# Optimization experiments

Hardware: AMD Instinct MI355X
Metric: run time of the kernel (lower is better)

## Reference

```python
"""One post-norm (DeepNorm) hybrid decoder layer with two parallel, gated token-mixer branches.

x: (BATCH, SEQ, D_MODEL) float32 -> returns (BATCH, SEQ, D_MODEL).
Branch A: causal dilated sliding-window attention (LongNet-style mixture of dilations, NoPE),
  three head groups with (window, dilation) = (128,1), (512,4), (2048,16); per head slot the three
  group outputs are combined with weights proportional to their softmax denominators.
Branch B: causal multi-scale pooling mixer (PoolFormer-style: trailing mean minus token) over four
  channel groups with windows 2, 4, 8, 16, then per-group linear map and per-channel scale.
Each branch output is multiplied by its own SiLU gate path (Mamba-block widening), projected to
D_MODEL, merged with per-channel sigmoid gates (Griffin-style), passed through one output
projection, and the residual is x <- LayerNorm(alpha * x + out).
"""
import jax, jax.numpy as jnp
from jax import lax
import numpy as np

D_MODEL = 2048
BATCH = 2
SEQ = 4096
DEPTH = 1

HEAD_DIM = 128
N_HEAD_SLOTS = 8
DILATED_GROUPS = ((128, 1), (512, 4), (2048, 16))
N_GROUPS = len(DILATED_GROUPS)
ATTN_WIDTH = N_HEAD_SLOTS * HEAD_DIM
POOL_WINDOWS = (2, 4, 8, 16)
N_POOL_GROUPS = len(POOL_WINDOWS)
POOL_WIDTH = D_MODEL // 2
POOL_GROUP = POOL_WIDTH // N_POOL_GROUPS
N_BRANCHES = 2
SPLIT_SIZES = (N_GROUPS * ATTN_WIDTH,
               N_GROUPS * ATTN_WIDTH,
               N_GROUPS * ATTN_WIDTH,
               ATTN_WIDTH,
               POOL_WIDTH,
               POOL_WIDTH,
               N_BRANCHES * D_MODEL)
IN_WIDTH = sum(SPLIT_SIZES)
DEEPNORM_ALPHA = (2.0 * DEPTH) ** 0.25
DEEPNORM_BETA = (8.0 * DEPTH) ** -0.25
LN_EPS = 1e-5
NEG_INF = -1e30


def layer_norm(x, gamma, beta):
    xf = x.astype(jnp.float32)
    mu = jnp.mean(xf, axis=-1, keepdims=True)
    var = jnp.mean(jnp.square(xf - mu), axis=-1, keepdims=True)
    y = (xf - mu) * lax.rsqrt(var + LN_EPS) * gamma.astype(jnp.float32) + beta.astype(jnp.float32)
    return y.astype(x.dtype)


def dilated_window_attention(q, k, v, window, dilation):
    """Causal dilated sliding window: query t attends to t, t-d, t-2d, ..., t-window.
    q, k, v: (B, S, H, hd). Returns output (B, S, H, hd) float32 and log-denominator (B, S, H)."""
    B, S, H, hd = q.shape
    steps = window // dilation
    span = steps * dilation
    Sp = -(-S // span) * span
    L = Sp // dilation
    nb = L // steps

    def to_blocks(t):
        t = jnp.pad(t, ((0, 0), (0, Sp - S), (0, 0), (0, 0)))
        t = t.reshape(B, L, dilation, H, hd).transpose(0, 2, 1, 3, 4)
        return t.reshape(B, dilation, nb, steps, H, hd)

    def with_prev(t):
        prev = jnp.pad(t[:, :, :-1], ((0, 0), (0, 0), (1, 0), (0, 0), (0, 0), (0, 0)))
        return jnp.concatenate([prev, t], axis=3)

    qb = to_blocks(q)
    kb = with_prev(to_blocks(k))
    vb = with_prev(to_blocks(v))
    scores = jnp.einsum('brnqhd,brnkhd->brnhqk', qb, kb,
                        preferred_element_type=jnp.float32) * (hd ** -0.5)
    qi = np.arange(steps)[:, None]
    kj = np.arange(2 * steps)[None, :]
    dist = steps + qi - kj
    blk = np.arange(nb)[:, None, None]
    mask = (dist >= 0) & (dist <= steps) & ((blk > 0) | (kj >= steps))[...]
    scores = jnp.where(jnp.asarray(mask)[None, None, :, None], scores, NEG_INF)
    m = jnp.max(scores, axis=-1, keepdims=True)
    e = jnp.exp(scores - m)
    den = jnp.sum(e, axis=-1)
    o = jnp.einsum('brnhqk,brnkhd->brnqhd', e.astype(v.dtype), vb,
                   preferred_element_type=jnp.float32)
    o = o / jnp.transpose(den, (0, 1, 2, 4, 3))[..., None]
    lse = m[..., 0] + jnp.log(den)
    o = o.reshape(B, dilation, L, H, hd).transpose(0, 2, 1, 3, 4).reshape(B, Sp, H, hd)[:, :S]
    lse = jnp.transpose(lse, (0, 1, 2, 4, 3)).reshape(B, dilation, L, H)
    lse = lse.transpose(0, 2, 1, 3).reshape(B, Sp, H)[:, :S]
    return o, lse


def causal_pool_mixer(u, w_pool, pool_scale):
    """u: (B, S, POOL_WIDTH). Per channel group: trailing-window mean minus the token itself,
    then a per-group linear map and per-channel scale."""
    B, S, _ = u.shape
    uf = u.astype(jnp.float32)
    c = jnp.concatenate([jnp.zeros((B, 1, POOL_WIDTH), jnp.float32), jnp.cumsum(uf, axis=1)], axis=1)
    hi = np.arange(1, S + 1)
    outs = []
    for g, w in enumerate(POOL_WINDOWS):
        lo = np.maximum(hi - w, 0)
        cnt = np.minimum(hi, w).astype(np.float32)
        sl = slice(g * POOL_GROUP, (g + 1) * POOL_GROUP)
        window_sum = jnp.take(c[..., sl], hi, axis=1) - jnp.take(c[..., sl], lo, axis=1)
        outs.append(window_sum / jnp.asarray(cnt)[None, :, None] - uf[..., sl])
    p = jnp.stack(outs, axis=2).astype(u.dtype)
    y = jnp.einsum('bsgc,gcd->bsgd', p, w_pool).reshape(B, S, POOL_WIDTH)
    return y * pool_scale


def hybrid_layer(x, w_in, b_gate, w_pool, pool_scale, w_proj_attn, w_proj_pool, w_out, ln_gamma, ln_beta):
    B, S, _ = x.shape
    h = jnp.einsum('bsd,de->bse', x, w_in)
    idx = list(np.cumsum(SPLIT_SIZES)[:-1])
    q, k, v, z_attn, u_pool, z_pool, g_pre = jnp.split(h, idx, axis=-1)
    q = q.reshape(B, S, N_GROUPS, N_HEAD_SLOTS, HEAD_DIM)
    k = k.reshape(B, S, N_GROUPS, N_HEAD_SLOTS, HEAD_DIM)
    v = v.reshape(B, S, N_GROUPS, N_HEAD_SLOTS, HEAD_DIM)
    outs, lses = [], []
    for g, (window, dilation) in enumerate(DILATED_GROUPS):
        o_g, lse_g = dilated_window_attention(q[:, :, g], k[:, :, g], v[:, :, g], window, dilation)
        outs.append(o_g)
        lses.append(lse_g)
    wts = jax.nn.softmax(jnp.stack(lses, axis=0), axis=0)
    o = jnp.sum(wts[..., None] * jnp.stack(outs, axis=0), axis=0).reshape(B, S, ATTN_WIDTH)
    y_attn = o.astype(x.dtype) * jax.nn.silu(z_attn)
    y_pool = causal_pool_mixer(u_pool, w_pool, pool_scale) * jax.nn.silu(z_pool)
    gates = jax.nn.sigmoid((g_pre + b_gate).astype(jnp.float32)).astype(x.dtype)
    g_attn, g_pool = jnp.split(gates, 2, axis=-1)
    merged = g_attn * jnp.einsum('bsc,cd->bsd', y_attn, w_proj_attn) \
        + g_pool * jnp.einsum('bsc,cd->bsd', y_pool, w_proj_pool)
    out = jnp.einsum('bsd,de->bse', merged, w_out)
    return layer_norm(DEEPNORM_ALPHA * x + out, ln_gamma, ln_beta)


def setup_inputs(seed: int = 0) -> dict:
    key = jax.random.key(seed)
    ks = jax.random.split(key, 11)
    f32 = jnp.float32
    x = jax.random.normal(ks[0], (BATCH, SEQ, D_MODEL), f32)
    w_in = jax.random.normal(ks[1], (DEPTH, D_MODEL, IN_WIDTH), f32) * D_MODEL ** -0.5
    b_gate = jax.random.normal(ks[2], (DEPTH, N_BRANCHES * D_MODEL), f32) * 0.02
    w_pool = jax.random.normal(ks[3], (DEPTH, N_POOL_GROUPS, POOL_GROUP, POOL_GROUP), f32) * POOL_GROUP ** -0.5
    pool_scale = 1.0 + 0.02 * jax.random.normal(ks[4], (DEPTH, POOL_WIDTH), f32)
    w_proj_attn = jax.random.normal(ks[5], (DEPTH, ATTN_WIDTH, D_MODEL), f32) * ATTN_WIDTH ** -0.5 * DEEPNORM_BETA
    w_proj_pool = jax.random.normal(ks[6], (DEPTH, POOL_WIDTH, D_MODEL), f32) * POOL_WIDTH ** -0.5 * DEEPNORM_BETA
    w_out = jax.random.normal(ks[7], (DEPTH, D_MODEL, D_MODEL), f32) * D_MODEL ** -0.5 * DEEPNORM_BETA
    ln_gamma = 1.0 + 0.02 * jax.random.normal(ks[8], (DEPTH, D_MODEL), f32)
    ln_beta = 0.02 * jax.random.normal(ks[9], (DEPTH, D_MODEL), f32)
    return {"x": x, "w_in": w_in, "b_gate": b_gate, "w_pool": w_pool, "pool_scale": pool_scale,
            "w_proj_attn": w_proj_attn, "w_proj_pool": w_proj_pool, "w_out": w_out,
            "ln_gamma": ln_gamma, "ln_beta": ln_beta}


def reference(x, w_in, b_gate, w_pool, pool_scale, w_proj_attn, w_proj_pool, w_out, ln_gamma, ln_beta):
    for layer in range(DEPTH):
        x = hybrid_layer(x, w_in[layer], b_gate[layer], w_pool[layer], pool_scale[layer],
                         w_proj_attn[layer], w_proj_pool[layer], w_out[layer],
                         ln_gamma[layer], ln_beta[layer])
    return x
```

## Files before the change

kernel.hip:

```cpp
#include <hip/hip_runtime.h>
#include <hip/hip_cooperative_groups.h>
#include <cstdio>
#include <cstdint>
namespace cg = cooperative_groups;

namespace pg8 {
#define PG8_LAS __attribute__((address_space(3)))
typedef unsigned short bf16_t;
typedef short bf16x8 __attribute__((ext_vector_type(8)));
typedef float f32x4 __attribute__((ext_vector_type(4)));
typedef unsigned u32x4 __attribute__((ext_vector_type(4)));
constexpr int BM = 256, BK = 64, HALF = 128, HTB = HALF * BK * 2  , STAGE_BYTES = 8 * HTB, NXCD = 8, WGM = 8;

__host__ __device__ __forceinline__ int lds_byte(int r, int c) { const int st = (r >> 4) * 2 + (c >> 5), rr = r & 15, cc = c & 31, ob = rr * 64 + cc * 2; return st * 1024 + (ob ^ (((ob >> 9) & 1) << 5)); }
__host__ __device__ __forceinline__ void stage_rc(int b, int& R, int& C) { const int st = b / 1024, sb = b % 1024, swz = sb ^ (((sb >> 9) & 1) << 5); R = (st >> 1) * 16 + swz / 64; C = (st & 1) * 32 + (swz % 64) / 2; }
__host__ __device__ __forceinline__ int perm32(int rho) { const int n = rho >> 4, i = rho & 15; return 8 * (i >> 2) + 4 * n + (i & 3); }

struct Unit { int pm, pn, pk; };
struct Gemm { const bf16_t* A; const bf16_t* Bt; int M, N, K, lda, ldb, a_pn_off, kpart; };

struct StaticOrder {
    int nM, nN, nwg, G, c;
    __host__ __device__ void init(int M, int N, int G_, int c_) { nM = M / BM; nN = N / BM; nwg = nM * nN; G = G_; c = c_; }
    __host__ __device__ bool next(int i, Unit& u) const {
        const long L = (long)i * G + c; if (L >= nwg) return false;
        int wgid = (int)L; { const int q = nwg / NXCD, r = nwg % NXCD, xcd = wgid % NXCD, off = wgid / NXCD; wgid = (xcd < r ? xcd * (q + 1) : r * (q + 1) + (xcd - r) * q) + off; }
        const int nig = WGM * nN, gid = wgid / nig, fm = gid * WGM, gsz = (nM - fm) < WGM ? (nM - fm) : WGM;
        u.pm = fm + ((wgid % nig) % gsz); u.pn = (wgid % nig) / gsz; u.pk = 0; return true;
    }
    __device__ __forceinline__ void a_ready(const Unit&) const {}
    __device__ __forceinline__ void done(const Unit&) const {}
};
struct HalfOrder {
    StaticOrder base;
    __host__ __device__ void init(int M, int N, int G_, int c_) { base.init(M, N, G_, c_); }
    __host__ __device__ bool next(int i, Unit& u) const { if (!base.next(i >> 1, u)) return false; u.pk = i & 1; return true; }
    __device__ __forceinline__ void a_ready(const Unit&) const {}
    __device__ __forceinline__ void done(const Unit&) const {}
};

template <class Epi, class Sched, bool ALIGN_EPI = false, bool SP2 = false>
__device__ __forceinline__ void gemm_phase(PG8_LAS unsigned char* lds, const Gemm g, const Sched& S, const Epi& E) {
    const int tid = threadIdx.x, wid = __builtin_amdgcn_readfirstlane(tid >> 6), lane = tid & 63, wr = wid >> 2, wc = wid & 3, fr = lane & 15, fq = lane >> 4;
    const int K = g.K, nt = K / BK;
    unsigned voffA[2], voffB[2];
#pragma unroll
    for (int i = 0; i < 2; ++i) { int R, C; stage_rc(tid * 16 + i * 8192, R, C); const int Rb = Epi::PERM ? ((R & ~31) + perm32(R & 31)) : R;
        voffA[i] = (unsigned)(R * g.lda + C) * 2u; voffB[i] = (unsigned)(Rb * g.ldb + C) * 2u; }
    const size_t kstep = (size_t)(BK * 2);
    const size_t hstepA = (size_t)HALF * g.lda * 2, hstepB = (size_t)HALF * g.ldb * 2;
    const size_t tstepA = 2 * hstepA, tstepB = 2 * hstepB;
    const unsigned ldsw = (unsigned)wid * 1024u;
    const int aoff = lds_byte(wr * 64 + fr, fq * 8), boff = lds_byte(wc * 32 + fr, fq * 8);
#define PG8_SA(b, h) (((b) * 2 + (h)) * HTB)
#define PG8_SB(b, h) ((4 + (b) * 2 + (h)) * HTB)
#define PG8_STAGE(bufoff, gbase, voff) do { _Pragma("unroll") for (int _i = 0; _i < 2; ++_i) \
        __builtin_amdgcn_global_load_lds((const unsigned*)((const char*)(gbase) + (voff)[_i]), (PG8_LAS unsigned*)(lds + (bufoff) + ldsw + _i * 8192), 16, 0, 0); } while (0)
#define PG8_LDA(dst, b, h) do { _Pragma("unroll") for (int m = 0; m < 4; ++m) _Pragma("unroll") for (int k = 0; k < 2; ++k) dst[m][k] = *(const PG8_LAS bf16x8*)(lds + PG8_SA(b, h) + aoff + m * 2048 + k * 1024); } while (0)
#define PG8_LDB(dst, b, h) do { _Pragma("unroll") for (int n = 0; n < 2; ++n) _Pragma("unroll") for (int k = 0; k < 2; ++k) dst[n][k] = *(const PG8_LAS bf16x8*)(lds + PG8_SB(b, h) + boff + n * 2048 + k * 1024); } while (0)
#define PG8_MMA(ai, bj, At, Bt) do { __builtin_amdgcn_s_setprio(1); _Pragma("unroll") for (int m = 0; m < 4; ++m) _Pragma("unroll") for (int n = 0; n < 2; ++n) _Pragma("unroll") for (int k = 0; k < 2; ++k) \
        acc[ai][bj][m][n] = __builtin_amdgcn_mfma_f32_16x16x32_bf16(Bt[n][k], At[m][k], acc[ai][bj][m][n], 0, 0, 0); __builtin_amdgcn_s_setprio(0); } while (0)
#define PG8_WAIT_V(n) asm volatile("s_waitcnt vmcnt(" #n ")" ::: "memory")
#define PG8_WAIT_L(n) asm volatile("s_waitcnt lgkmcnt(" #n ")" ::: "memory")
#define PG8_BAR __builtin_amdgcn_s_barrier()
#define PG8_SCHED __builtin_amdgcn_sched_barrier(0)
    Unit cur, nxt; int ui = 0;
    if (!S.next(0, cur)) return;
    f32x4 acc[2][2][4][2];
#pragma unroll
    for (int a = 0; a < 2; ++a)
#pragma unroll
        for (int b = 0; b < 2; ++b)
#pragma unroll
            for (int m = 0; m < 4; ++m)
#pragma unroll
                for (int n = 0; n < 2; ++n) acc[a][b][m][n] = (f32x4){0.f, 0.f, 0.f, 0.f};
    bf16x8 At[4][2], B0[2][2], B1[2][2];
    const char* cA = (const char*)g.A + (size_t)cur.pm * tstepA + (size_t)cur.pn * g.a_pn_off + (size_t)cur.pk * g.kpart; const char* cB = (const char*)g.Bt + (size_t)cur.pn * tstepB + (size_t)cur.pk * g.kpart;
    S.a_ready(cur);
    if constexpr (SP2) {
        PG8_STAGE(PG8_SB(0, 0), cB, voffB); PG8_STAGE(PG8_SB(0, 1), cB + hstepB, voffB); PG8_STAGE(PG8_SA(0, 0), cA, voffA); PG8_STAGE(PG8_SA(0, 1), cA + hstepA, voffA);
        if (wr == 1) PG8_BAR;
        PG8_WAIT_V(2); PG8_BAR;
        PG8_STAGE(PG8_SB(1, 0), cB + kstep, voffB); PG8_STAGE(PG8_SA(1, 0), cA + kstep, voffA); PG8_STAGE(PG8_SB(1, 1), cB + hstepB + kstep, voffB);
        PG8_WAIT_V(6); PG8_BAR;
    } else {
        PG8_STAGE(PG8_SB(0, 0), cB, voffB); PG8_STAGE(PG8_SA(0, 0), cA, voffA); PG8_STAGE(PG8_SB(0, 1), cB + hstepB, voffB); PG8_STAGE(PG8_SA(0, 1), cA + hstepA, voffA);
        if (wr == 1) PG8_BAR;
        PG8_WAIT_V(4); PG8_BAR;
        PG8_STAGE(PG8_SB(1, 0), cB + kstep, voffB); PG8_STAGE(PG8_SA(1, 0), cA + kstep, voffA); PG8_STAGE(PG8_SB(1, 1), cB + hstepB + kstep, voffB);
        PG8_WAIT_V(6); PG8_BAR;
    }
    for (;;) {
        const bool has_next = S.next(ui + 1, nxt);
        const char* nA = has_next ? (const char*)g.A + (size_t)nxt.pm * tstepA + (size_t)nxt.pn * g.a_pn_off + (size_t)nxt.pk * g.kpart : cA; const char* nB = has_next ? (const char*)g.Bt + (size_t)nxt.pn * tstepB + (size_t)nxt.pk * g.kpart : cB;
#pragma nounroll
        for (int t = 0; t < nt; t += 2) {
            const bool last = (t == nt - 2);
            const char* a1 = cA + (size_t)(t + 1) * kstep;
            const char* a2 = last ? nA : cA + (size_t)(t + 2) * kstep; const char* b2 = last ? nB : cB + (size_t)(t + 2) * kstep;
            const char* a3 = a2 + kstep; const char* b3 = b2 + kstep;
            if (last && has_next) S.a_ready(nxt);
            if constexpr (SP2) {
            PG8_LDB(B0, 0, 0); PG8_LDB(B1, 0, 1); PG8_SCHED; PG8_LDA(At, 0, 0); PG8_STAGE(PG8_SA(1, 1), a1 + hstepA, voffA);
            PG8_WAIT_V(8); PG8_WAIT_L(0); PG8_BAR; PG8_MMA(0, 0, At, B0); PG8_MMA(0, 1, At, B1); PG8_BAR; PG8_SCHED;
            PG8_LDA(At, 0, 1); PG8_STAGE(PG8_SB(0, 0), b2, voffB); PG8_STAGE(PG8_SB(0, 1), b2 + hstepB, voffB); PG8_STAGE(PG8_SA(0, 0), a2, voffA);
            PG8_WAIT_V(8); PG8_WAIT_L(0); PG8_BAR; PG8_MMA(1, 0, At, B0); PG8_MMA(1, 1, At, B1); PG8_BAR; PG8_SCHED;
            PG8_LDB(B0, 1, 0); PG8_LDB(B1, 1, 1); PG8_SCHED; PG8_LDA(At, 1, 0); PG8_STAGE(PG8_SA(0, 1), a2 + hstepA, voffA);
            PG8_WAIT_V(8); PG8_WAIT_L(0); PG8_BAR; PG8_MMA(0, 0, At, B0); PG8_MMA(0, 1, At, B1); PG8_BAR; PG8_SCHED;
            PG8_LDA(At, 1, 1); PG8_STAGE(PG8_SB(1, 0), b3, voffB); PG8_STAGE(PG8_SB(1, 1), b3 + hstepB, voffB); PG8_STAGE(PG8_SA(1, 0), a3, voffA);
            PG8_WAIT_V(8); PG8_WAIT_L(0); PG8_BAR; PG8_MMA(1, 0, At, B0); PG8_MMA(1, 1, At, B1); PG8_BAR; PG8_SCHED;
            } else {
            PG8_LDB(B0, 0, 0); PG8_SCHED; PG8_LDA(At, 0, 0); PG8_STAGE(PG8_SA(1, 1), a1 + hstepA, voffA);
            PG8_WAIT_L(8); PG8_BAR; PG8_WAIT_L(0); PG8_MMA(0, 0, At, B0); PG8_BAR; PG8_SCHED;
            PG8_LDB(B1, 0, 1); PG8_STAGE(PG8_SB(0, 0), b2, voffB);
            PG8_BAR; PG8_WAIT_L(0); PG8_MMA(0, 1, At, B1); PG8_BAR;
            PG8_LDA(At, 0, 1); PG8_STAGE(PG8_SA(0, 0), a2, voffA);
            PG8_BAR; PG8_WAIT_L(0); PG8_MMA(1, 0, At, B0); PG8_BAR; PG8_SCHED;
            PG8_STAGE(PG8_SB(0, 1), b2 + hstepB, voffB);
            PG8_WAIT_V(6); PG8_BAR; PG8_MMA(1, 1, At, B1); PG8_BAR;
            PG8_LDB(B0, 1, 0); PG8_SCHED; PG8_LDA(At, 1, 0); PG8_STAGE(PG8_SA(0, 1), a2 + hstepA, voffA);
            PG8_WAIT_L(8); PG8_BAR; PG8_WAIT_L(0); PG8_MMA(0, 0, At, B0); PG8_BAR; PG8_SCHED;
            PG8_LDB(B1, 1, 1); PG8_STAGE(PG8_SB(1, 0), b3, voffB);
            PG8_BAR; PG8_WAIT_L(0); PG8_MMA(0, 1, At, B1); PG8_BAR;
            PG8_LDA(At, 1, 1); PG8_STAGE(PG8_SA(1, 0), a3, voffA);
            PG8_BAR; PG8_WAIT_L(0); PG8_MMA(1, 0, At, B0); PG8_BAR; PG8_SCHED;
            PG8_STAGE(PG8_SB(1, 1), b3 + hstepB, voffB);
            PG8_WAIT_V(6); PG8_BAR; PG8_MMA(1, 1, At, B1); PG8_BAR;
            }
        }
        if constexpr (ALIGN_EPI) { if (wr == 0) PG8_BAR; }
        if constexpr (!Epi::AFTER_DRAIN) { E(acc, cur, wr, wc, fr, fq); S.done(cur); }
        if (!has_next) break;
        if (!(Epi::MIDK && cur.pk == 0))
#pragma unroll
        for (int a = 0; a < 2; ++a)
#pragma unroll
            for (int b = 0; b < 2; ++b)
#pragma unroll
                for (int m = 0; m < 4; ++m)
#pragma unroll
                    for (int n = 0; n < 2; ++n) acc[a][b][m][n] = (f32x4){0.f, 0.f, 0.f, 0.f};
        cur = nxt; cA = nA; cB = nB; ++ui;
        if constexpr (ALIGN_EPI) { if (wr == 1) PG8_BAR; }
    }
    PG8_WAIT_V(0);
    if constexpr (!ALIGN_EPI) { if (wr == 0) PG8_BAR; }
    PG8_BAR;
    if constexpr (Epi::AFTER_DRAIN) { E.fused(acc, cur, wr, wc, fr, fq, lds, wid, lane); S.done(cur); }
#undef PG8_SA
#undef PG8_SB
#undef PG8_STAGE
#undef PG8_LDA
#undef PG8_LDB
#undef PG8_MMA
#undef PG8_WAIT_V
#undef PG8_WAIT_L
#undef PG8_BAR
#undef PG8_SCHED
}
}

namespace pg8 {
typedef float f32x2_t __attribute__((ext_vector_type(2))); typedef __bf16 bf16x2_t __attribute__((ext_vector_type(2)));
__device__ __forceinline__ unsigned cvtpk(float lo, float hi) { f32x2_t v = {lo, hi}; bf16x2_t b = __builtin_convertvector(v, bf16x2_t); return __builtin_bit_cast(unsigned, b); }
__device__ __forceinline__ float bf_lo(unsigned w) { return __uint_as_float(w << 16); }
__device__ __forceinline__ float bf_hi(unsigned w) { return __uint_as_float(w & 0xffff0000u); }
__device__ __forceinline__ float sigmoidf_(float v) { return __builtin_amdgcn_rcpf(1.0f + __builtin_amdgcn_exp2f(-1.4426950408889634f * v)); }
__device__ __forceinline__ u32x4 pack8(const f32x4& a, const f32x4& b) { u32x4 w; w.x = cvtpk(a[0], a[1]); w.y = cvtpk(a[2], a[3]); w.z = cvtpk(b[0], b[1]); w.w = cvtpk(b[2], b[3]); return w; }
__device__ __forceinline__ void unpack8(const u32x4& w, f32x4& a, f32x4& b) { a = (f32x4){bf_lo(w.x), bf_hi(w.x), bf_lo(w.y), bf_hi(w.y)}; b = (f32x4){bf_lo(w.z), bf_hi(w.z), bf_lo(w.w), bf_hi(w.w)}; }

constexpr int HW = 16384;
constexpr float QSCALE = 0.08838834764831845f * 1.4426950408889634f;
struct EpiH {
    static constexpr bool PERM = true, AFTER_DRAIN = false, MIDK = false;
    bf16_t* H; const float* b_gate;
    __device__ __forceinline__ void operator()(const f32x4 (&acc)[2][2][4][2], const Unit& u, int wr, int wc, int fr, int fq) const {
        const int colt = u.pn * BM, row0 = u.pm * BM + wr * 64 + fr, col0 = colt + wc * 32 + 8 * fq;
        const int mode = colt < 3072 ? 1 : (colt < 9216 ? 0 : (colt < 10240 ? 2 : (colt < 11264 ? 0 : (colt < 12288 ? 2 : 3))));
        f32x4 bv[2][2];
#pragma unroll
        for (int bj = 0; bj < 2; ++bj)
#pragma unroll
            for (int n = 0; n < 2; ++n) bv[bj][n] = (mode == 3) ? *(const f32x4*)(b_gate + (col0 - 12288) + bj * HALF + 4 * n) : (f32x4){0.f, 0.f, 0.f, 0.f};
#pragma unroll
        for (int ai = 0; ai < 2; ++ai)
#pragma unroll
            for (int m = 0; m < 4; ++m) { bf16_t* rowp = H + (size_t)(row0 + ai * HALF + m * 16) * HW + col0;
#pragma unroll
                for (int bj = 0; bj < 2; ++bj) { f32x4 v0 = acc[ai][bj][m][0], v1 = acc[ai][bj][m][1];
                    if (mode == 1) { v0 = v0 * QSCALE; v1 = v1 * QSCALE; }
                    else if (mode == 2) {
#pragma unroll
                        for (int e = 0; e < 4; ++e) { v0[e] = v0[e] * sigmoidf_(v0[e]); v1[e] = v1[e] * sigmoidf_(v1[e]); } }
                    else if (mode == 3) { v0 = v0 + bv[bj][0]; v1 = v1 + bv[bj][1];
#pragma unroll
                        for (int e = 0; e < 4; ++e) { v0[e] = sigmoidf_(v0[e]); v1[e] = sigmoidf_(v1[e]); } }
                    *(u32x4*)(rowp + bj * HALF) = pack8(v0, v1); } }
    }
};
struct EpiPool {
    static constexpr bool PERM = true, AFTER_DRAIN = false, MIDK = false;
    const bf16_t* H; const float* pool_scale; bf16_t* Y;
    __device__ __forceinline__ void operator()(const f32x4 (&acc)[2][2][4][2], const Unit& u, int wr, int wc, int fr, int fq) const {
        const int row0 = u.pm * BM + wr * 64 + fr, col0 = u.pn * BM + wc * 32 + 8 * fq;
#pragma unroll
        for (int bj = 0; bj < 2; ++bj) { const int col = col0 + bj * HALF;
            const f32x4 s0 = *(const f32x4*)(pool_scale + col), s1 = *(const f32x4*)(pool_scale + col + 4);
#pragma unroll
            for (int ai = 0; ai < 2; ++ai)
#pragma unroll
                for (int m = 0; m < 4; ++m) { const size_t row = (size_t)(row0 + ai * HALF + m * 16);
                    f32x4 z0, z1; unpack8(*(const u32x4*)(H + row * HW + 11264 + col), z0, z1);
                    *(u32x4*)(Y + row * 2048 + 1024 + col) = pack8(acc[ai][bj][m][0] * s0 * z0, acc[ai][bj][m][1] * s1 * z1);
                    if (m & 1) asm volatile("" ::: "memory"); } }
    }
};
struct EpiMerge {
    static constexpr bool PERM = true, AFTER_DRAIN = false, MIDK = true;
    const bf16_t* H; bf16_t* Mg;
    __device__ __forceinline__ void operator()(f32x4 (&acc)[2][2][4][2], const Unit& u, int wr, int wc, int fr, int fq) const {
        const int row0 = u.pm * BM + wr * 64 + fr, col0 = u.pn * BM + wc * 32 + 8 * fq;
        if (u.pk == 0) {
#pragma unroll
        for (int ai = 0; ai < 2; ++ai)
#pragma unroll
            for (int m = 0; m < 4; ++m) { const bf16_t* hp = H + (size_t)(row0 + ai * HALF + m * 16) * HW + 12288 + col0;
#pragma unroll
                for (int bj = 0; bj < 2; ++bj) { f32x4 a0, a1, p0, p1; unpack8(*(const u32x4*)(hp + bj * HALF), a0, a1); unpack8(*(const u32x4*)(hp + 2048 + bj * HALF), p0, p1);
#pragma unroll
                    for (int e = 0; e < 4; ++e) { acc[ai][bj][m][0][e] *= a0[e] * __builtin_amdgcn_rcpf(p0[e]); acc[ai][bj][m][1][e] *= a1[e] * __builtin_amdgcn_rcpf(p1[e]); } } }
        } else {
#pragma unroll
        for (int ai = 0; ai < 2; ++ai)
#pragma unroll
            for (int m = 0; m < 4; ++m) { const size_t row = (size_t)(row0 + ai * HALF + m * 16);
#pragma unroll
                for (int bj = 0; bj < 2; ++bj) { const int col = col0 + bj * HALF; f32x4 p0, p1; unpack8(*(const u32x4*)(H + row * HW + 14336 + col), p0, p1);
                    *(u32x4*)(Mg + row * 2048 + col) = pack8(acc[ai][bj][m][0] * p0, acc[ai][bj][m][1] * p1); } }
        }
    }
};
struct EpiOut {
    static constexpr bool PERM = true, AFTER_DRAIN = false, MIDK = false;
    const float* x; float* out; float alpha;
    __device__ __forceinline__ void operator()(const f32x4 (&acc)[2][2][4][2], const Unit& u, int wr, int wc, int fr, int fq) const {
        const int row0 = u.pm * BM + wr * 64 + fr, col0 = u.pn * BM + wc * 32 + 8 * fq;
#pragma unroll
        for (int ai = 0; ai < 2; ++ai)
#pragma unroll
            for (int m = 0; m < 4; ++m) { const size_t off = (size_t)(row0 + ai * HALF + m * 16) * 2048 + col0;
#pragma unroll
                for (int bj = 0; bj < 2; ++bj)
#pragma unroll
                    for (int n = 0; n < 2; ++n) { const f32x4 xv = *(const f32x4*)(x + off + bj * HALF + 4 * n); *(f32x4*)(out + off + bj * HALF + 4 * n) = xv * alpha + acc[ai][bj][m][n]; } }
    }
};
}

#define LAS __attribute__((address_space(3)))
typedef unsigned short bf16_t;
typedef short bf16x8 __attribute__((ext_vector_type(8)));
typedef short s16x4 __attribute__((ext_vector_type(4)));
typedef float f32x4 __attribute__((ext_vector_type(4)));
typedef unsigned u32x4 __attribute__((ext_vector_type(4)));
typedef unsigned u32x2 __attribute__((ext_vector_type(2)));
using pg8::cvtpk; using pg8::pack8; using pg8::unpack8;

constexpr int SEQ = 4096, NTOK = 8192, DM = 2048, HW = 16384, NTHREADS = 512;
constexpr size_t MiB = 1u << 20;
constexpr size_t WS_WINT = 0, WS_XB = 64 * MiB, WS_WPT = 96 * MiB, WS_WOT = 104 * MiB, WS_WPLT = 112 * MiB, WS_LSE = 113 * MiB, WS_H = 128 * MiB, WS_END = 384 * MiB;
constexpr size_t WS_OG = 0, WS_PP = 48 * MiB, WS_Y = 64 * MiB, WS_MG = 0;
constexpr int LDS_BYTES = 147456;
constexpr int LDS_KOFF = 0, LDS_VOFF = 65536;
constexpr float LN_EPS = 1e-5f;
#ifndef PHMASK
#define PHMASK 0x7f
#endif
constexpr float ALPHA = 1.189207115002721f;

__device__ __forceinline__ void p0_transpose_item(const float* __restrict__ W, int N, bf16_t* __restrict__ WT, int ldo, int koff, LAS float* scr, int item, int lane) {
    const int nblk = N / 32, kb = item / nblk, nb = item % nblk, k0 = 64 * kb, n0 = 32 * nb;
#pragma unroll 8
    for (int i = 0; i < 32; ++i) { const int kk = 2 * i + (lane >> 5); scr[kk * 33 + (lane & 31)] = W[(size_t)(k0 + kk) * N + n0 + (lane & 31)]; }
    asm volatile("s_waitcnt lgkmcnt(0)" ::: "memory");
    const int c = lane & 7;
#pragma unroll
    for (int j = 0; j < 4; ++j) { const int n = (lane >> 3) + 8 * j; const LAS float* s = scr + (8 * c) * 33 + n;
        u32x4 o; o.x = cvtpk(s[0 * 33], s[1 * 33]); o.y = cvtpk(s[2 * 33], s[3 * 33]); o.z = cvtpk(s[4 * 33], s[5 * 33]); o.w = cvtpk(s[6 * 33], s[7 * 33]);
        *(u32x4*)(WT + (size_t)(n0 + n) * ldo + koff + k0 + 8 * c) = o; }
    asm volatile("s_waitcnt lgkmcnt(0)" ::: "memory");
}

__device__ __forceinline__ unsigned offk(int row, int ch) { return (unsigned)(row * 256 + 16 * (ch ^ (row & 15))); }
__device__ __forceinline__ unsigned offv(int row, int ch) { return (unsigned)(row * 256 + 16 * (ch ^ (((row & 3) << 2) | ((row >> 2) & 3)))); }
typedef short v4i16_t __attribute__((ext_vector_type(4)));
__device__ __forceinline__ s16x4 vtr(LAS unsigned char* p) { return __builtin_bit_cast(s16x4, __builtin_amdgcn_ds_read_tr16_b64_v4i16((LAS v4i16_t*)p)); }
#define MFMA16(a, b, c) __builtin_amdgcn_mfma_f32_16x16x32_bf16((a), (b), (c), 0, 0, 0)

__device__ __forceinline__ void attn_unit(LAS unsigned char* lds, const bf16_t* __restrict__ H, bf16_t* __restrict__ Og, float* __restrict__ Lse, int unit) {
    const int tid = threadIdx.x, lane = tid & 63, wid = __builtin_amdgcn_readfirstlane(tid >> 6);
    const int blk = unit & 31, h = (unit >> 5) & 7, bg = unit >> 8, g = bg % 3, b = bg / 3;
    const int dsh = 2 * g, dil = 1 << dsh, r = blk & (dil - 1), n = blk >> dsh;
    const size_t tok0 = (size_t)b * SEQ + r;
    const int qcol = g * 1024 + h * 128;
    const int ql = lane & 15, g4 = lane >> 4;
    const int qi = 16 * wid + ql;
    const size_t qtok = tok0 + ((size_t)(n * 128 + qi) << dsh);
    bf16x8 qf[4];
    { const bf16_t* qp = H + qtok * HW + qcol + 8 * g4;
#pragma unroll
      for (int s = 0; s < 4; ++s) qf[s] = *(const bf16x8*)(qp + 32 * s); }
    {
        const int ch = tid & 15, r0 = tid >> 4;
        u32x4 kv[8], vv[8];
#pragma unroll
        for (int i = 0; i < 8; ++i) { const int row = r0 + 32 * i, j = (n - 1) * 128 + row;
            if (j >= 0) { const bf16_t* p = H + (tok0 + ((size_t)j << dsh)) * HW + 3072 + qcol + ch * 8; kv[i] = *(const u32x4*)p; vv[i] = *(const u32x4*)(p + 3072); }
            else { kv[i] = (u32x4){0u, 0u, 0u, 0u}; vv[i] = (u32x4){0u, 0u, 0u, 0u}; } }
#pragma unroll
        for (int i = 0; i < 8; ++i) { const int row = r0 + 32 * i;
            *(LAS u32x4*)(lds + LDS_KOFF + offk(row, ch)) = kv[i]; *(LAS u32x4*)(lds + LDS_VOFF + offv(row, ch)) = vv[i]; }
    }
    __syncthreads();
    f32x4 sc[9];
#pragma unroll
    for (int kt = 0; kt < 9; ++kt) { f32x4 a = (f32x4){0.f, 0.f, 0.f, 0.f}; const int krow = 16 * (wid + kt) + ql;
#pragma unroll
        for (int s = 0; s < 4; ++s) { const bf16x8 kf = *(const LAS bf16x8*)(lds + LDS_KOFF + offk(krow, 4 * s + g4)); a = MFMA16(kf, qf[s], a); }
        sc[kt] = a; }
    float mx = -INFINITY;
#pragma unroll
    for (int kt = 0; kt < 9; ++kt)
#pragma unroll
        for (int i = 0; i < 4; ++i) { const int dist = 16 * kt + 4 * g4 + i - ql, kj = 16 * (wid + kt) + 4 * g4 + i;
            const bool ok = (dist >= 0) && (dist <= 128) && (n > 0 || kj >= 128);
            const float v = ok ? sc[kt][i] : -INFINITY; sc[kt][i] = v; mx = fmaxf(mx, v); }
    mx = fmaxf(mx, __shfl_xor(mx, 16)); mx = fmaxf(mx, __shfl_xor(mx, 32));
    float l = 0.f;
#pragma unroll
    for (int kt = 0; kt < 9; ++kt)
#pragma unroll
        for (int i = 0; i < 4; ++i) { const float e = __builtin_amdgcn_exp2f(sc[kt][i] - mx); sc[kt][i] = e; l += e; }
    l += __shfl_xor(l, 16); l += __shfl_xor(l, 32);
    bf16x8 pf[5];
#pragma unroll
    for (int ks = 0; ks < 5; ++ks) { u32x4 w; w.x = cvtpk(sc[2 * ks][0], sc[2 * ks][1]); w.y = cvtpk(sc[2 * ks][2], sc[2 * ks][3]);
        if (2 * ks + 1 < 9) { w.z = cvtpk(sc[(2 * ks + 1) % 9][0], sc[(2 * ks + 1) % 9][1]); w.w = cvtpk(sc[(2 * ks + 1) % 9][2], sc[(2 * ks + 1) % 9][3]); } else { w.z = 0u; w.w = 0u; }
        pf[ks] = __builtin_bit_cast(bf16x8, w); }
    f32x4 o[8];
#pragma unroll
    for (int dt = 0; dt < 8; ++dt) o[dt] = (f32x4){0.f, 0.f, 0.f, 0.f};
    const int q4 = ql >> 2, p = ql & 3;
#pragma unroll
    for (int ks = 0; ks < 5; ++ks) { const int row0 = (16 * (wid + 2 * ks) + 4 * g4 + q4) & 255, row1 = (row0 + 16) & 255;
#pragma unroll
        for (int dt = 0; dt < 8; ++dt) { const int ch = 2 * dt + (p >> 1);
            const s16x4 lo = vtr(lds + LDS_VOFF + offv(row0, ch) + 8 * (p & 1)), hi = vtr(lds + LDS_VOFF + offv(row1, ch) + 8 * (p & 1));
            const bf16x8 vf = __builtin_shufflevector(lo, hi, 0, 1, 2, 3, 4, 5, 6, 7);
            o[dt] = MFMA16(vf, pf[ks], o[dt]); } }
    const float inv = 1.0f / l;
    bf16_t* op = Og + ((size_t)g * NTOK + qtok) * 1024 + h * 128 + 4 * g4;
#pragma unroll
    for (int dt = 0; dt < 8; ++dt) { u32x2 w; w.x = cvtpk(o[dt][0] * inv, o[dt][1] * inv); w.y = cvtpk(o[dt][2] * inv, o[dt][3] * inv); *(u32x2*)(op + 16 * dt) = w; }
    if (g4 == 0) Lse[((size_t)g * NTOK + qtok) * 8 + h] = mx + __builtin_amdgcn_logf(l);
    __syncthreads();
}

__device__ __forceinline__ void poolprep(const bf16_t* __restrict__ H, bf16_t* __restrict__ Pp, int gt, int NT) {
    for (int it = gt; it < NTOK * 128; it += NT) {
        const int tok = it >> 7, cc = it & 127, w = 2 << (cc >> 5), t = tok & (SEQ - 1), cnt = (t + 1 < w) ? t + 1 : w;
        const bf16_t* up = H + (size_t)tok * HW + 10240 + cc * 8;
        f32x4 s0 = (f32x4){0.f, 0.f, 0.f, 0.f}, s1 = s0, u0, u1;
        unpack8(*(const u32x4*)up, u0, u1); s0 = u0; s1 = u1;
        for (int k = 1; k < cnt; ++k) { f32x4 a, c; unpack8(*(const u32x4*)(up - (size_t)k * HW), a, c); s0 += a; s1 += c; }
        const float rc = 1.0f / (float)cnt;
        *(u32x4*)(Pp + (size_t)tok * 1024 + cc * 8) = pack8(s0 * rc - u0, s1 * rc - u1);
    }
}
__device__ __forceinline__ void combine(const bf16_t* __restrict__ H, const bf16_t* __restrict__ Og, const float* __restrict__ Lse, bf16_t* __restrict__ Y, int gt, int NT) {
    for (int it = gt; it < NTOK * 128; it += NT) {
        const int tok = it >> 7, cc = it & 127, hh = cc >> 4;
        const float l0 = Lse[((size_t)0 * NTOK + tok) * 8 + hh], l1 = Lse[((size_t)1 * NTOK + tok) * 8 + hh], l2 = Lse[((size_t)2 * NTOK + tok) * 8 + hh];
        const float mx = fmaxf(l0, fmaxf(l1, l2));
        float w0 = __builtin_amdgcn_exp2f(l0 - mx), w1 = __builtin_amdgcn_exp2f(l1 - mx), w2 = __builtin_amdgcn_exp2f(l2 - mx);
        const float inv = 1.0f / (w0 + w1 + w2); w0 *= inv; w1 *= inv; w2 *= inv;
        f32x4 a0, a1, b0, b1, c0, c1, z0, z1;
        unpack8(*(const u32x4*)(Og + ((size_t)0 * NTOK + tok) * 1024 + cc * 8), a0, a1);
        unpack8(*(const u32x4*)(Og + ((size_t)1 * NTOK + tok) * 1024 + cc * 8), b0, b1);
        unpack8(*(const u32x4*)(Og + ((size_t)2 * NTOK + tok) * 1024 + cc * 8), c0, c1);
        unpack8(*(const u32x4*)(H + (size_t)tok * HW + 9216 + cc * 8), z0, z1);
        *(u32x4*)(Y + (size_t)tok * 2048 + cc * 8) = pack8((a0 * w0 + b0 * w1 + c0 * w2) * z0, (a1 * w0 + b1 * w1 + c1 * w2) * z1);
    }
}
__device__ __forceinline__ float wave_sum(float v) {
#pragma unroll
    for (int o = 1; o < 64; o <<= 1) v += __shfl_xor(v, o);
    return v;
}

struct Args { const float* x; const float* w_in; const float* b_gate; const float* w_pool; const float* pool_scale; const float* w_pa; const float* w_pp; const float* w_out; const float* gamma; const float* beta; float* out; unsigned char* ws; };

__global__ void __launch_bounds__(NTHREADS, 2) hybrid_fwd(Args a) {
    extern __shared__ __attribute__((aligned(16))) unsigned char lds_raw[];
    LAS unsigned char* lds = (LAS unsigned char*)lds_raw;
    cg::grid_group grid = cg::this_grid();
    const int tid = threadIdx.x, lane = tid & 63, wave = __builtin_amdgcn_readfirstlane(tid >> 6);
    const int G = gridDim.x, bx = blockIdx.x;
    const int gt = bx * NTHREADS + tid, NT = G * NTHREADS, gw = bx * 8 + wave, NGW = G * 8;
    unsigned char* ws = a.ws;
    bf16_t* WinT = (bf16_t*)(ws + WS_WINT); bf16_t* XB = (bf16_t*)(ws + WS_XB); bf16_t* WpT = (bf16_t*)(ws + WS_WPT); bf16_t* WoT = (bf16_t*)(ws + WS_WOT); bf16_t* WplT = (bf16_t*)(ws + WS_WPLT);
    float* Lse = (float*)(ws + WS_LSE); bf16_t* H = (bf16_t*)(ws + WS_H); bf16_t* Og = (bf16_t*)(ws + WS_OG); bf16_t* Pp = (bf16_t*)(ws + WS_PP); bf16_t* Y = (bf16_t*)(ws + WS_Y); bf16_t* Mg = (bf16_t*)(ws + WS_MG);

    if (PHMASK & 1) {
        LAS float* scr = (LAS float*)(lds + wave * 16384);
        constexpr int I_IN = (2048 / 64) * (16384 / 32), I_PA = (1024 / 64) * (2048 / 32), I_PP = I_PA, I_O = (2048 / 64) * (2048 / 32), I_PL = (256 / 64) * (256 / 32);
        constexpr int NITEMS = I_IN + I_PA + I_PP + I_O + 4 * I_PL;
        for (int it = gw; it < NITEMS; it += NGW) {
            int r = it;
            if (r < I_IN) { p0_transpose_item(a.w_in, 16384, WinT, 2048, 0, scr, r, lane); continue; } r -= I_IN;
            if (r < I_PA) { p0_transpose_item(a.w_pa, 2048, WpT, 2048, 0, scr, r, lane); continue; } r -= I_PA;
            if (r < I_PP) { p0_transpose_item(a.w_pp, 2048, WpT, 2048, 1024, scr, r, lane); continue; } r -= I_PP;
            if (r < I_O) { p0_transpose_item(a.w_out, 2048, WoT, 2048, 0, scr, r, lane); continue; } r -= I_O;
            const int gq = r / I_PL; p0_transpose_item(a.w_pool + (size_t)gq * 65536, 256, WplT + (size_t)gq * 65536, 256, 0, scr, r % I_PL, lane);
        }
        for (int it = gt; it < NTOK * DM / 8; it += NT) { const f32x4 v0 = *(const f32x4*)(a.x + (size_t)it * 8), v1 = *(const f32x4*)(a.x + (size_t)it * 8 + 4); *(u32x4*)(XB + (size_t)it * 8) = pack8(v0, v1); }
    }
    grid.sync();
    if (PHMASK & 2) {
        pg8::Gemm g{XB, WinT, NTOK, HW, DM, DM, DM, 0, 0}; pg8::StaticOrder S; S.init(NTOK, HW, G, bx);
        pg8::EpiH E{H, a.b_gate};
        pg8::gemm_phase<pg8::EpiH, pg8::StaticOrder, true, true>(lds, g, S, E);
    }
    grid.sync();
    if (PHMASK & 4) { for (int u = bx; u < 2 * 3 * 8 * 32; u += G) attn_unit(lds, H, Og, Lse, u); }
    if (PHMASK & 4) poolprep(H, Pp, gt, NT);
    grid.sync();
    if (PHMASK & 8) combine(H, Og, Lse, Y, gt, NT);
    if (PHMASK & 8) {
        pg8::Gemm g{Pp, WplT, NTOK, 1024, 256, 1024, 256, 512, 0}; pg8::StaticOrder S; S.init(NTOK, 1024, G, bx);
        pg8::EpiPool E{H, a.pool_scale, Y};
        pg8::gemm_phase<pg8::EpiPool, pg8::StaticOrder, true, true>(lds, g, S, E);
    }
    grid.sync();
    if (PHMASK & 16) {
        pg8::Gemm g{Y, WpT, NTOK, DM, 1024, DM, DM, 0, 2048}; pg8::HalfOrder S; S.init(NTOK, DM, G, bx);
        pg8::EpiMerge E{H, Mg};
        pg8::gemm_phase<pg8::EpiMerge, pg8::HalfOrder, true, true>(lds, g, S, E);
    }
    grid.sync();
    if (PHMASK & 32) {
        pg8::Gemm g{Mg, WoT, NTOK, DM, DM, DM, DM, 0, 0}; pg8::StaticOrder S; S.init(NTOK, DM, G, bx);
        pg8::EpiOut E{a.x, a.out, ALPHA};
        pg8::gemm_phase<pg8::EpiOut, pg8::StaticOrder, true, true>(lds, g, S, E);
    }
    grid.sync();
    if (PHMASK & 64) for (int row = gw; row < NTOK; row += NGW) {
        float* rp = a.out + (size_t)row * DM + 4 * lane;
        f32x4 v[8]; float s = 0.f;
#pragma unroll
        for (int j = 0; j < 8; ++j) { v[j] = *(const f32x4*)(rp + 256 * j); s += (v[j][0] + v[j][1]) + (v[j][2] + v[j][3]); }
        const float mean = wave_sum(s) * (1.0f / DM); float q = 0.f;
#pragma unroll
        for (int j = 0; j < 8; ++j) { v[j] = v[j] - mean; q += (v[j][0] * v[j][0] + v[j][1] * v[j][1]) + (v[j][2] * v[j][2] + v[j][3] * v[j][3]); }
        const float rstd = 1.0f / sqrtf(wave_sum(q) * (1.0f / DM) + LN_EPS);
#pragma unroll
        for (int j = 0; j < 8; ++j) { const f32x4 gm = *(const f32x4*)(a.gamma + 4 * lane + 256 * j), bt = *(const f32x4*)(a.beta + 4 * lane + 256 * j); *(f32x4*)(rp + 256 * j) = v[j] * rstd * gm + bt; }
    }
}

extern "C" void kernel_launch(void* const* d_in, const int* in_sizes, int n_in, void* d_out, int out_size, void* d_ws, size_t ws_size, hipStream_t stream) {
    static int grid = 0;
    if (grid == 0) {
        if (n_in != 10 || in_sizes[0] != NTOK * DM || out_size != NTOK * DM || ws_size < WS_END) { fprintf(stderr, "kernel_launch: unexpected shapes / workspace (n_in %d, in0 %d, out %d, ws %zu)\n", n_in, n_in > 0 ? in_sizes[0] : -1, out_size, ws_size); grid = -1; return; }
        int dev = 0, cus = 0, per_cu = 0;
        if (hipGetDevice(&dev) != hipSuccess || hipDeviceGetAttribute(&cus, hipDeviceAttributeMultiprocessorCount, dev) != hipSuccess) { grid = -1; return; }
        if (hipFuncSetAttribute((const void*)hybrid_fwd, hipFuncAttributeMaxDynamicSharedMemorySize, LDS_BYTES) != hipSuccess) { fprintf(stderr, "kernel_launch: hipFuncSetAttribute failed\n"); grid = -1; return; }
        if (hipOccupancyMaxActiveBlocksPerMultiprocessor(&per_cu, (const void*)hybrid_fwd, NTHREADS, LDS_BYTES) != hipSuccess || per_cu < 1) { fprintf(stderr, "kernel_launch: occupancy query says %d blocks per CU\n", per_cu); (void)hipGetLastError(); grid = -1; return; }
        grid = cus * 1;
        if (grid % 8 != 0) { fprintf(stderr, "kernel_launch: grid %d not a multiple of 8\n", grid); }
    }
    if (grid < 0) return;
    Args a{};
    a.x = (const float*)d_in[0]; a.w_in = (const float*)d_in[1]; a.b_gate = (const float*)d_in[2]; a.w_pool = (const float*)d_in[3]; a.pool_scale = (const float*)d_in[4];
    a.w_pa = (const float*)d_in[5]; a.w_pp = (const float*)d_in[6]; a.w_out = (const float*)d_in[7]; a.gamma = (const float*)d_in[8]; a.beta = (const float*)d_in[9];
    a.out = (float*)d_out; a.ws = (unsigned char*)d_ws;
    void* args[] = {&a};
    hipError_t e = hipLaunchCooperativeKernel((const void*)hybrid_fwd, dim3(grid), dim3(NTHREADS), args, LDS_BYTES, stream);
    if (e != hipSuccess) fprintf(stderr, "kernel_launch: cooperative launch failed: %s (grid %d)\n", hipGetErrorString(e), grid);
}
```

Before: 1.034 ms.

## Replace cooperative grid syncs with hierarchical per-XCD atomic barrier

Adds a two-level barrier: blocks first count in per-XCD counters, then one leader per XCD joins a top-level counter, with spin waits that sleep and give up after a time-out. Five of the six cooperative grid.sync calls between phases are replaced by this barrier, aiming to cut cross-die atomic traffic and barrier latency. Debug macros for repeating phases (DUPMASK) are also added but default to off. Risks include memory-ordering subtleties, the time-out break silently dropping correctness, and barrier counters that are reset only by block 0 before the first grid.sync.

```diff
diff --git a/kernel.hip b/kernel.hip
--- a/kernel.hip
+++ b/kernel.hip
@@ -270,6 +270,8 @@
 constexpr int SEQ = 4096, NTOK = 8192, DM = 2048, HW = 16384, NTHREADS = 512;
 constexpr size_t MiB = 1u << 20;
 constexpr size_t WS_WINT = 0, WS_XB = 64 * MiB, WS_WPT = 96 * MiB, WS_WOT = 104 * MiB, WS_WPLT = 112 * MiB, WS_LSE = 113 * MiB, WS_H = 128 * MiB, WS_END = 384 * MiB;
+constexpr size_t WS_BAR = 114 * MiB;
+constexpr int MISC_OFF = 131072;
 constexpr size_t WS_OG = 0, WS_PP = 48 * MiB, WS_Y = 64 * MiB, WS_MG = 0;
 constexpr int LDS_BYTES = 147456;
 constexpr int LDS_KOFF = 0, LDS_VOFF = 65536;
@@ -277,6 +279,9 @@
 #ifndef PHMASK
 #define PHMASK 0x7f
 #endif
+#define DUPMASK 0
+#define NREP(k) (1 + ((DUPMASK >> (k)) & 1))
+#define GSYNC() do { xcd_barrier(xbar); if (DUPMASK & 128) xcd_barrier(xbar); } while (0)
 constexpr float ALPHA = 1.189207115002721f;
 
 __device__ __forceinline__ void p0_transpose_item(const float* __restrict__ W, int N, bf16_t* __restrict__ WT, int ldo, int koff, LAS float* scr, int item, int lane) {
@@ -399,6 +404,74 @@
     return v;
 }
 
+#define XB_TMO      128
+#define XB_XCNT(j)  (256  + 64 * (j))
+#define XB_XSUB(j)  (1280 + 64 * (j))
+#define XB_XGEN(j)  (2304 + 64 * (j))
+#define XB_TOP      3328
+#define XB_TOPGEN   3392
+#define XCD_BAR_WORDS 3456
+#define XB_SPIN_CAP (1u << 18)
+
+__device__ __forceinline__ unsigned xb_ld(unsigned* p)              { return __hip_atomic_load(p, __ATOMIC_RELAXED, __HIP_MEMORY_SCOPE_AGENT); }
+__device__ __forceinline__ unsigned xb_add(unsigned* p, unsigned v) { return __hip_atomic_fetch_add(p, v, __ATOMIC_RELAXED, __HIP_MEMORY_SCOPE_AGENT); }
+__device__ __forceinline__ unsigned xb_xcc_id() { return (unsigned)__builtin_amdgcn_s_getreg((3 << 11) | 20) & 0xFu; }
+#define XB_SPIN(cond, bar) do { unsigned _sp = 0; while (cond) { __builtin_amdgcn_s_sleep(1); \
+    if ((++_sp & 255u) == 0u) { if (xb_ld(&(bar)[XB_TMO])) break; if (_sp > XB_SPIN_CAP) { atomicAdd(&(bar)[XB_TMO], 1u); break; } } } } while (0)
+
+struct XcdBarrier {
+    unsigned* bar; unsigned x;
+    volatile LAS unsigned* st;
+};
+
+__device__ __forceinline__ XcdBarrier xcd_barrier_post(unsigned* bar, volatile LAS unsigned* st) {
+    XcdBarrier b; b.bar = bar; b.x = xb_xcc_id(); b.st = st;
+    if (threadIdx.x == 0) (void)xb_add(&bar[XB_XCNT(b.x)], 1u);
+    return b;
+}
+__device__ __forceinline__ void xcd_barrier_complete(unsigned* bar, unsigned x, unsigned& nloc, unsigned& nx) {
+    const unsigned G = gridDim.x * gridDim.y * gridDim.z;
+    unsigned sum, cnt, mine, sp = 0u;
+    for (;;) {
+        sum = 0u; cnt = 0u; mine = 0u;
+#pragma unroll
+        for (unsigned j = 0; j < 16; ++j) { const unsigned c = xb_ld(&bar[XB_XCNT(j)]); sum += c; cnt += (c > 0u) ? 1u : 0u; mine = (j == x) ? c : mine; }
+        if (sum == G) break;
+        __builtin_amdgcn_s_sleep(1);
+        if ((++sp & 255u) == 0u) { if (xb_ld(&bar[XB_TMO])) break; if (sp > XB_SPIN_CAP) { atomicAdd(&bar[XB_TMO], 1u); break; } }
+    }
+    nloc = mine > 0u ? mine : 1u; nx = cnt > 0u ? cnt : 1u;
+}
+
+__device__ __forceinline__ void xcd_barrier(const XcdBarrier& b) {
+    asm volatile("s_waitcnt vmcnt(0)" ::: "memory");
+    __syncthreads();
+    if (threadIdx.x == 0) {
+        unsigned* bar = b.bar;
+        __builtin_amdgcn_s_waitcnt(0);
+        unsigned nloc = b.st[0], nx = b.st[1];
+        if (nloc == 0u) { xcd_barrier_complete(bar, b.x, nloc, nx); b.st[0] = nloc; b.st[1] = nx; }
+        const unsigned old = xb_add(&bar[XB_XSUB(b.x)], 1u);
+        const unsigned gen = old / nloc;
+        if (old + 1u == (gen + 1u) * nloc) {
+            __builtin_amdgcn_fence(__ATOMIC_RELEASE, "agent");
+            asm volatile("s_waitcnt vmcnt(0)" ::: "memory");
+            const unsigned og = xb_add(&bar[XB_TOP], 1u);
+            const unsigned tg = og / nx;
+            if (og + 1u == (tg + 1u) * nx) xb_add(&bar[XB_TOPGEN], 1u);
+            else XB_SPIN(xb_ld(&bar[XB_TOPGEN]) == tg, bar);
+            __builtin_amdgcn_fence(__ATOMIC_ACQUIRE, "agent");
+            xb_add(&bar[XB_XGEN(b.x)], 1u);
+            asm volatile("s_waitcnt vmcnt(0)" ::: "memory");
+        } else {
+            XB_SPIN(xb_ld(&bar[XB_XGEN(b.x)]) == gen, bar);
+            __builtin_amdgcn_fence(__ATOMIC_ACQUIRE, "agent");
+            asm volatile("s_waitcnt vmcnt(0)" ::: "memory");
+        }
+    }
+    __syncthreads();
+}
+
 struct Args { const float* x; const float* w_in; const float* b_gate; const float* w_pool; const float* pool_scale; const float* w_pa; const float* w_pp; const float* w_out; const float* gamma; const float* beta; float* out; unsigned char* ws; };
 
 __global__ void __launch_bounds__(NTHREADS, 2) hybrid_fwd(Args a) {
@@ -412,7 +485,12 @@
     bf16_t* WinT = (bf16_t*)(ws + WS_WINT); bf16_t* XB = (bf16_t*)(ws + WS_XB); bf16_t* WpT = (bf16_t*)(ws + WS_WPT); bf16_t* WoT = (bf16_t*)(ws + WS_WOT); bf16_t* WplT = (bf16_t*)(ws + WS_WPLT);
     float* Lse = (float*)(ws + WS_LSE); bf16_t* H = (bf16_t*)(ws + WS_H); bf16_t* Og = (bf16_t*)(ws + WS_OG); bf16_t* Pp = (bf16_t*)(ws + WS_PP); bf16_t* Y = (bf16_t*)(ws + WS_Y); bf16_t* Mg = (bf16_t*)(ws + WS_MG);
 
-    if (PHMASK & 1) {
+    unsigned* barw = (unsigned*)(ws + WS_BAR);
+    volatile LAS unsigned* MISC = (volatile LAS unsigned*)(lds + MISC_OFF);
+    if (tid < 32) MISC[tid] = 0u;
+    if (bx == 0) for (int i = tid; i < XCD_BAR_WORDS; i += NTHREADS) __hip_atomic_store(barw + i, 0u, __ATOMIC_RELAXED, __HIP_MEMORY_SCOPE_AGENT);
+    __syncthreads();
+    for (int rep_ = 0; rep_ < NREP(0); ++rep_) if (PHMASK & 1) {
         LAS float* scr = (LAS float*)(lds + wave * 16384);
         constexpr int I_IN = (2048 / 64) * (16384 / 32), I_PA = (1024 / 64) * (2048 / 32), I_PP = I_PA, I_O = (2048 / 64) * (2048 / 32), I_PL = (256 / 64) * (256 / 32);
         constexpr int NITEMS = I_IN + I_PA + I_PP + I_O + 4 * I_PL;
@@ -427,34 +505,35 @@
         for (int it = gt; it < NTOK * DM / 8; it += NT) { const f32x4 v0 = *(const f32x4*)(a.x + (size_t)it * 8), v1 = *(const f32x4*)(a.x + (size_t)it * 8 + 4); *(u32x4*)(XB + (size_t)it * 8) = pack8(v0, v1); }
     }
     grid.sync();
-    if (PHMASK & 2) {
+    XcdBarrier xbar = xcd_barrier_post(barw, MISC + 8);
+    for (int rep_ = 0; rep_ < NREP(1); ++rep_) if (PHMASK & 2) {
         pg8::Gemm g{XB, WinT, NTOK, HW, DM, DM, DM, 0, 0}; pg8::StaticOrder S; S.init(NTOK, HW, G, bx);
         pg8::EpiH E{H, a.b_gate};
         pg8::gemm_phase<pg8::EpiH, pg8::StaticOrder, true, true>(lds, g, S, E);
     }
-    grid.sync();
-    if (PHMASK & 4) { for (int u = bx; u < 2 * 3 * 8 * 32; u += G) attn_unit(lds, H, Og, Lse, u); }
-    if (PHMASK & 4) poolprep(H, Pp, gt, NT);
-    grid.sync();
-    if (PHMASK & 8) combine(H, Og, Lse, Y, gt, NT);
-    if (PHMASK & 8) {
+    GSYNC();
+    for (int rep_ = 0; rep_ < NREP(2); ++rep_) if (PHMASK & 4) { for (int u = bx; u < 2 * 3 * 8 * 32; u += G) attn_unit(lds, H, Og, Lse, u); }
+    for (int rep_ = 0; rep_ < NREP(2); ++rep_) if (PHMASK & 4) poolprep(H, Pp, gt, NT);
+    GSYNC();
+    for (int rep_ = 0; rep_ < NREP(3); ++rep_) if (PHMASK & 8) combine(H, Og, Lse, Y, gt, NT);
+    for (int rep_ = 0; rep_ < NREP(3); ++rep_) if (PHMASK & 8) {
         pg8::Gemm g{Pp, WplT, NTOK, 1024, 256, 1024, 256, 512, 0}; pg8::StaticOrder S; S.init(NTOK, 1024, G, bx);
         pg8::EpiPool E{H, a.pool_scale, Y};
         pg8::gemm_phase<pg8::EpiPool, pg8::StaticOrder, true, true>(lds, g, S, E);
     }
-    grid.sync();
-    if (PHMASK & 16) {
+    GSYNC();
+    for (int rep_ = 0; rep_ < NREP(4); ++rep_) if (PHMASK & 16) {
         pg8::Gemm g{Y, WpT, NTOK, DM, 1024, DM, DM, 0, 2048}; pg8::HalfOrder S; S.init(NTOK, DM, G, bx);
         pg8::EpiMerge E{H, Mg};
         pg8::gemm_phase<pg8::EpiMerge, pg8::HalfOrder, true, true>(lds, g, S, E);
     }
-    grid.sync();
-    if (PHMASK & 32) {
+    GSYNC();
+    for (int rep_ = 0; rep_ < NREP(5); ++rep_) if (PHMASK & 32) {
         pg8::Gemm g{Mg, WoT, NTOK, DM, DM, DM, DM, 0, 0}; pg8::StaticOrder S; S.init(NTOK, DM, G, bx);
         pg8::EpiOut E{a.x, a.out, ALPHA};
         pg8::gemm_phase<pg8::EpiOut, pg8::StaticOrder, true, true>(lds, g, S, E);
     }
-    grid.sync();
+    GSYNC();
     if (PHMASK & 64) for (int row = gw; row < NTOK; row += NGW) {
         float* rp = a.out + (size_t)row * DM + 4 * lane;
         f32x4 v[8]; float s = 0.f;
```

After: 910.7 us. 1.14x faster.
